# Optimization experiments

Measured on AMD Instinct MI355X. Metric: run time of the kernel, lower is better.

The kernel has to match this reference:

```python
import jax, jax.numpy as jnp
from jax import lax
import numpy as np

D_MODEL = 1024
BATCH = 2
SEQ = 8192
DEPTH = 1
DEC_BATCH = 128
DEC_SEQ = 8
PAST_LEN = 2048
PAGE_SIZE = 128

D_MIX = D_MODEL
HG_HEADS = 8
HG_DK = 64
HG_DV = 64
HG_QK = HG_HEADS * HG_DK
HG_WIDTH = HG_HEADS * HG_DV
HG_CHUNK = 64
SB_HEADS = 8
SB_DH = 64
SB_WIDTH = SB_HEADS * SB_DH
SB_QBLOCK = 128
SB_SCALE = SB_DH ** -0.5
SB_BIAS_INIT = -7.0
N_MEM = 256
CA_HEADS = 4
CA_DH = D_MODEL // CA_HEADS
D_FF = 2816
CONV_W = 3
RMS_EPS = 1e-6
D_IN = 2 * HG_QK + 2 * HG_WIDTH + 3 * SB_WIDTH


def rmsnorm(x, g):
    xf = x.astype(jnp.float32)
    y = xf * lax.rsqrt(jnp.mean(xf * xf, axis=-1, keepdims=True) + RMS_EPS)
    return (y * g.astype(jnp.float32)).astype(x.dtype)


def hgrn2_recurrence(q, logf, k, v, s0, chunk):
    n, t, h, dk = q.shape
    dv = v.shape[-1]
    nc = t // chunk

    def to_chunks(a):
        return a.reshape(n, nc, chunk, h, a.shape[-1]).transpose(1, 0, 2, 3, 4)

    causal = jnp.tril(jnp.ones((chunk, chunk), dtype=bool))[None, :, :, None, None]

    def step(s, inp):
        qc, lfc, kc, vc = inp
        b = jnp.cumsum(lfc, axis=1)
        o_inter = jnp.einsum('nthk,nhkv->nthv', qc * jnp.exp(b), s)
        diff = jnp.where(causal, b[:, :, None] - b[:, None, :], 0.0)
        decay = jnp.where(causal, jnp.exp(diff), 0.0)
        att = jnp.einsum('nthk,ntshk,nshk->nhts', qc, decay, kc)
        o_intra = jnp.einsum('nhts,nshv->nthv', att, vc)
        b_last = b[:, -1]
        s_new = jnp.exp(b_last)[..., None] * s + jnp.einsum(
            'nshk,nshv->nhkv', kc * jnp.exp(b_last[:, None] - b), vc)
        return s_new, o_inter + o_intra

    s_t, o = lax.scan(step, s0, (to_chunks(q), to_chunks(logf), to_chunks(k), to_chunks(v)))
    return o.transpose(1, 0, 2, 3, 4).reshape(n, t, h, dv), s_t


def sb_attend(q, k, v, bias, q_pos, k_pos):
    z = jnp.einsum('nqhd,nkhd->nhqk', q.astype(jnp.float32), k.astype(jnp.float32)) * SB_SCALE
    z = z + bias.astype(jnp.float32)[None, :, None, None]
    strict = (k_pos[None, :] < q_pos[:, None])[None, None]
    c = jnp.where(strict, jax.nn.log_sigmoid(-z), 0.0)
    later = lax.cumsum(c, axis=3, reverse=True) - c
    a = jnp.where(strict, jnp.exp(jax.nn.log_sigmoid(z) + later), 0.0)
    return jnp.einsum('nhqk,nkhd->nqhd', a, v.astype(jnp.float32))


def stick_breaking(q, k, v, bias, q_offset):
    n, t, h, d = q.shape
    qb = min(SB_QBLOCK, t)
    nb = t // qb
    k_pos = jnp.arange(k.shape[1])

    def one_block(i):
        q_blk = lax.dynamic_slice_in_dim(q, i * qb, qb, axis=1)
        q_pos = q_offset + i * qb + jnp.arange(qb)
        return sb_attend(q_blk, k, v, bias, q_pos, k_pos)

    o = lax.map(one_block, jnp.arange(nb))
    return o.transpose(1, 0, 2, 3, 4).reshape(n, t, h, d)


def token_mix(h, p, lb, s0, past_k, past_v, chunk):
    n, t, _ = h.shape
    f32 = jnp.float32
    proj = h @ p['w_in']
    sizes = [HG_QK, HG_QK, HG_WIDTH, HG_WIDTH, SB_WIDTH, SB_WIDTH, SB_WIDTH]
    cuts = [int(c) for c in np.cumsum(sizes)[:-1]]
    hq, hf, hi, hgate, sq, sk, sv = jnp.split(proj, cuts, axis=-1)
    q = hq.reshape(n, t, HG_HEADS, HG_DK).astype(f32)
    f = lb + (1.0 - lb) * jax.nn.sigmoid(hf.reshape(n, t, HG_HEADS, HG_DK).astype(f32))
    vin = hi.reshape(n, t, HG_HEADS, HG_DV).astype(f32)
    o_hg, s_t = hgrn2_recurrence(q, jnp.log(f), 1.0 - f, vin, s0.astype(f32), chunk)
    o_hg = o_hg * lax.rsqrt(jnp.mean(o_hg * o_hg, axis=-1, keepdims=True) + RMS_EPS)
    o_hg = o_hg.reshape(n, t, HG_WIDTH) * p['hg_norm'].astype(f32) * jax.nn.silu(hgate.astype(f32))
    qs = sq.reshape(n, t, SB_HEADS, SB_DH)
    ks = sk.reshape(n, t, SB_HEADS, SB_DH)
    vs = sv.reshape(n, t, SB_HEADS, SB_DH)
    if past_k is None:
        keys, vals, offset = ks, vs, 0
    else:
        keys = jnp.concatenate([past_k.astype(ks.dtype), ks], axis=1)
        vals = jnp.concatenate([past_v.astype(vs.dtype), vs], axis=1)
        offset = past_k.shape[1]
    o_sb = stick_breaking(qs, keys, vals, p['sb_bias'], offset).reshape(n, t, SB_WIDTH)
    mixed = jnp.concatenate([o_hg, o_sb], axis=-1).astype(h.dtype) @ p['w_o']
    return mixed, s_t, ks, vs


def cross_attend(h, mk, mv, p):
    n, t, _ = h.shape
    q = (h @ p['w_cq']).reshape(n, t, CA_HEADS, CA_DH)
    s = jnp.einsum('nthd,nmhd->nhtm', q.astype(jnp.float32), mk.astype(jnp.float32)) * (CA_DH ** -0.5)
    pr = jax.nn.softmax(s, axis=-1)
    o = jnp.einsum('nhtm,nmhd->nthd', pr, mv.astype(jnp.float32))
    return o.reshape(n, t, CA_HEADS * CA_DH).astype(h.dtype) @ p['w_co']


def conv_ffn(h, p, buf):
    t = h.shape[1]
    u = h @ p['w_up']
    ext = jnp.concatenate([buf.astype(u.dtype), u], axis=1)
    c = p['conv_b'] + sum(p['conv_w'][j] * ext[:, j:j + t] for j in range(CONV_W))
    gate, val = jnp.split(c, 2, axis=-1)
    y = (jax.nn.gelu(gate, approximate=True) * val) @ p['w_down']
    return y, ext[:, t:]


def layer_forward(x, p, lb, s0, past_k, past_v, buf, mk, mv, chunk):
    mixed, s_t, k_new, v_new = token_mix(rmsnorm(x, p['g_mix_pre']), p, lb, s0, past_k, past_v, chunk)
    x = x + rmsnorm(mixed, p['g_mix_post'])
    x = x + rmsnorm(cross_attend(rmsnorm(x, p['g_ca_pre']), mk, mv, p), p['g_ca_post'])
    y, buf_new = conv_ffn(rmsnorm(x, p['g_ffn_pre']), p, buf)
    x = x + rmsnorm(y, p['g_ffn_post'])
    return x, s_t, k_new, v_new, buf_new


def memory_kv(mem, g, w_ck, w_cv):
    n = mem.shape[0]
    mn = rmsnorm(mem, g)
    mk = (mn @ w_ck).reshape(n, N_MEM, CA_HEADS, CA_DH)
    mv = (mn @ w_cv).reshape(n, N_MEM, CA_HEADS, CA_DH)
    return mk, mv


def setup_inputs(seed: int = 0) -> dict:
    key = jax.random.key(seed)
    ks = jax.random.split(key, 32)
    f32 = jnp.float32

    def nrm(k, shape, scale):
        return jax.random.normal(k, shape, f32) * scale

    def gain(k, shape):
        return 1.0 + 0.1 * jax.random.normal(k, shape, f32)

    n_pages = PAST_LEN // PAGE_SIZE
    n_pool = (DEC_BATCH * n_pages * 5) // 4
    perm = jax.random.permutation(ks[0], n_pool)
    page_table = perm[:DEC_BATCH * n_pages].reshape(DEC_BATCH, n_pages).astype(jnp.int32)
    return {
        'x_prompt': nrm(ks[1], (BATCH, SEQ, D_MODEL), 1.0),
        'x_sample': nrm(ks[2], (DEC_BATCH, DEC_SEQ, D_MODEL), 1.0),
        'cache_sb_k': nrm(ks[3], (DEPTH, n_pool, PAGE_SIZE, SB_HEADS, SB_DH), 1.0),
        'cache_sb_v': nrm(ks[4], (DEPTH, n_pool, PAGE_SIZE, SB_HEADS, SB_DH), 1.0),
        'state_hgrn': nrm(ks[5], (DEPTH, DEC_BATCH, HG_HEADS, HG_DK, HG_DV), 0.5),
        'state_ffn_conv': nrm(ks[6], (DEPTH, DEC_BATCH, CONV_W - 1, 2 * D_FF), 1.0),
        'cache_mem_k': nrm(ks[7], (DEPTH, DEC_BATCH, N_MEM, CA_HEADS, CA_DH), 1.0),
        'cache_mem_v': nrm(ks[8], (DEPTH, DEC_BATCH, N_MEM, CA_HEADS, CA_DH), 1.0),
        'page_table': page_table,
        'mem_prompt': nrm(ks[9], (BATCH, N_MEM, D_MODEL), 1.0),
        'w_in': nrm(ks[10], (DEPTH, D_MODEL, D_IN), D_MODEL ** -0.5),
        'hg_norm': gain(ks[11], (DEPTH, HG_WIDTH)),
        'hg_lb': nrm(ks[12], (DEPTH + 1, HG_QK), 0.5),
        'sb_bias': SB_BIAS_INIT + nrm(ks[29], (DEPTH, SB_HEADS), 0.5),
        'w_o': nrm(ks[13], (DEPTH, D_MIX, D_MODEL), D_MIX ** -0.5),
        'g_mix_pre': gain(ks[14], (DEPTH, D_MODEL)),
        'g_mix_post': gain(ks[15], (DEPTH, D_MODEL)),
        'g_ca_pre': gain(ks[16], (DEPTH, D_MODEL)),
        'g_ca_post': gain(ks[17], (DEPTH, D_MODEL)),
        'g_mem': gain(ks[18], (DEPTH, D_MODEL)),
        'w_cq': nrm(ks[19], (DEPTH, D_MODEL, D_MODEL), D_MODEL ** -0.5),
        'w_ck': nrm(ks[20], (DEPTH, D_MODEL, D_MODEL), D_MODEL ** -0.5),
        'w_cv': nrm(ks[21], (DEPTH, D_MODEL, D_MODEL), D_MODEL ** -0.5),
        'w_co': nrm(ks[22], (DEPTH, D_MODEL, D_MODEL), D_MODEL ** -0.5),
        'g_ffn_pre': gain(ks[23], (DEPTH, D_MODEL)),
        'g_ffn_post': gain(ks[24], (DEPTH, D_MODEL)),
        'w_up': nrm(ks[25], (DEPTH, D_MODEL, 2 * D_FF), D_MODEL ** -0.5),
        'conv_w': nrm(ks[26], (DEPTH, CONV_W, 2 * D_FF), CONV_W ** -0.5),
        'conv_b': nrm(ks[27], (DEPTH, 2 * D_FF), 0.01),
        'w_down': nrm(ks[28], (DEPTH, D_FF, D_MODEL), D_FF ** -0.5),
    }


def reference(x_prompt, x_sample, cache_sb_k, cache_sb_v, state_hgrn, state_ffn_conv,
              cache_mem_k, cache_mem_v, page_table, mem_prompt,
              w_in, hg_norm, hg_lb, sb_bias, w_o, g_mix_pre, g_mix_post, g_ca_pre, g_ca_post, g_mem,
              w_cq, w_ck, w_cv, w_co, g_ffn_pre, g_ffn_post, w_up, conv_w, conv_b, w_down):
    n_prompt, seq_len, _ = x_prompt.shape
    n_dec, dec_len, _ = x_sample.shape
    n_pages = page_table.shape[1]
    past_len = n_pages * PAGE_SIZE
    lower_bounds = jnp.cumsum(jax.nn.softmax(hg_lb.astype(jnp.float32), axis=0), axis=0)

    yp, ys = x_prompt, x_sample
    kp_l, vp_l, sp_l, bp_l, mkp_l, mvp_l = [], [], [], [], [], []
    ks_l, vs_l, ss_l, bs_l = [], [], [], []
    for l in range(DEPTH):
        p = {'w_in': w_in[l], 'hg_norm': hg_norm[l], 'sb_bias': sb_bias[l], 'w_o': w_o[l],
             'g_mix_pre': g_mix_pre[l], 'g_mix_post': g_mix_post[l],
             'g_ca_pre': g_ca_pre[l], 'g_ca_post': g_ca_post[l],
             'w_cq': w_cq[l], 'w_co': w_co[l],
             'g_ffn_pre': g_ffn_pre[l], 'g_ffn_post': g_ffn_post[l],
             'w_up': w_up[l], 'conv_w': conv_w[l], 'conv_b': conv_b[l], 'w_down': w_down[l]}
        lb = lower_bounds[l].reshape(HG_HEADS, HG_DK)

        mk_p, mv_p = memory_kv(mem_prompt, g_mem[l], w_ck[l], w_cv[l])
        s0_p = jnp.zeros((n_prompt, HG_HEADS, HG_DK, HG_DV), jnp.float32)
        buf_p = jnp.zeros((n_prompt, CONV_W - 1, 2 * D_FF), x_prompt.dtype)
        yp, s_p, k_p, v_p, nb_p = layer_forward(yp, p, lb, s0_p, None, None, buf_p,
                                                mk_p, mv_p, min(HG_CHUNK, seq_len))

        past_k = cache_sb_k[l][page_table].reshape(n_dec, past_len, SB_HEADS, SB_DH)
        past_v = cache_sb_v[l][page_table].reshape(n_dec, past_len, SB_HEADS, SB_DH)
        ys, s_s, k_s, v_s, nb_s = layer_forward(ys, p, lb, state_hgrn[l], past_k, past_v,
                                                state_ffn_conv[l], cache_mem_k[l], cache_mem_v[l],
                                                dec_len)

        kp_l.append(k_p); vp_l.append(v_p); sp_l.append(s_p); bp_l.append(nb_p)
        mkp_l.append(mk_p); mvp_l.append(mv_p)
        ks_l.append(k_s); vs_l.append(v_s); ss_l.append(s_s); bs_l.append(nb_s)

    return (yp, ys,
            jnp.stack(kp_l), jnp.stack(vp_l), jnp.stack(sp_l), jnp.stack(bp_l),
            jnp.stack(mkp_l), jnp.stack(mvp_l),
            jnp.stack(ks_l), jnp.stack(vs_l), jnp.stack(ss_l), jnp.stack(bs_l))
```

## Files before the change

kernel.hip:

```cpp
#include <hip/hip_runtime.h>
#include <cstdio>
#include <cstdint>
namespace pg8 {
#define PG8_LAS __attribute__((address_space(3)))
typedef unsigned short bf16_t;
typedef short bf16x8 __attribute__((ext_vector_type(8)));
typedef float f32x4 __attribute__((ext_vector_type(4)));
typedef unsigned u32x4 __attribute__((ext_vector_type(4)));
constexpr int BM = 256, BK = 64, HALF = 128, HTB = HALF * BK * 2  , STAGE_BYTES = 8 * HTB, NXCD = 8, WGM = 8;

__host__ __device__ __forceinline__ int lds_byte(int r, int c) { const int st = (r >> 4) * 2 + (c >> 5), rr = r & 15, cc = c & 31, ob = rr * 64 + cc * 2; return st * 1024 + (ob ^ (((ob >> 9) & 1) << 5)); }
__host__ __device__ __forceinline__ void stage_rc(int b, int& R, int& C) { const int st = b / 1024, sb = b % 1024, swz = sb ^ (((sb >> 9) & 1) << 5); R = (st >> 1) * 16 + swz / 64; C = (st & 1) * 32 + (swz % 64) / 2; }
__host__ __device__ __forceinline__ int perm32(int rho) { const int n = rho >> 4, i = rho & 15; return 8 * (i >> 2) + 4 * n + (i & 3); }

struct Unit { int pm, pn; };
struct Gemm { const bf16_t* A; const bf16_t* Bt; int M, N, K; };

struct StaticOrder {
    int nM, nN, nwg, G, c;
    __host__ __device__ void init(int M, int N, int G_, int c_) { nM = M / BM; nN = N / BM; nwg = nM * nN; G = G_; c = c_; }
    __host__ __device__ bool next(int i, Unit& u) const {
        const long L = (long)i * G + c; if (L >= nwg) return false;
        int wgid = (int)L; { const int q = nwg / NXCD, r = nwg % NXCD, xcd = wgid % NXCD, off = wgid / NXCD; wgid = (xcd < r ? xcd * (q + 1) : r * (q + 1) + (xcd - r) * q) + off; }
        const int nig = WGM * nN, gid = wgid / nig, fm = gid * WGM, gsz = (nM - fm) < WGM ? (nM - fm) : WGM;
// ... 513 lines not shown
#pragma unroll
        for (int db = 0; db < 4; ++db) { const int d0 = h * HD + 16 * db + 4 * g; const v2u gw = *(const v2u*)(GH + row * HW + d0); const f32x4 gn = *(const f32x4*)(hgn + d0);
            const float g0 = bflo(gw.x), g1 = bfhi(gw.x), g2 = bflo(gw.y), g3 = bfhi(gw.y);
            v2u w; w.x = pk_bf16(o[db][0] * r * gn.x * (g0 / (1.f + __expf(-g0))), o[db][1] * r * gn.y * (g1 / (1.f + __expf(-g1))));
            w.y = pk_bf16(o[db][2] * r * gn.z * (g2 / (1.f + __expf(-g2))), o[db][3] * r * gn.w * (g3 / (1.f + __expf(-g3))));
            *(v2u*)(OMIX + row * DM + d0) = w; }
    }
    LDS_WAIT();
}
typedef float f32x16 __attribute__((ext_vector_type(16)));
constexpr int SB_RS = 72;
constexpr int SB_TILE = 64 * SB_RS;
__device__ __forceinline__ f32x16 mfma32(bf16x8s a, bf16x8s b, f32x16 c) { return __builtin_amdgcn_mfma_f32_32x32x16_bf16(a, b, c, 0, 0, 0); }
__device__ __forceinline__ int sb_crow(int r, int hi) { return (r & 3) + 8 * (r >> 2) + 4 * hi; }
__device__ __forceinline__ void sb_subtile(const LAS bf16* Kp, const LAS bf16* Vp, const bf16x8s (&qf)[4], float bias2, bool diag, int key0, int qpos, int hi, float& Cc, f32x16& o0, f32x16& o1) {
    f32x16 p;
#pragma unroll
    for (int r = 0; r < 16; ++r) p[r] = bias2;
#pragma unroll
    for (int ks = 0; ks < 4; ++ks) { const bf16x8s kf = *(const LAS bf16x8s*)(Kp + 16 * ks); p = mfma32(kf, qf[ks], p); }
    float E = 1.f;
#pragma unroll
    for (int r = 0; r < 16; ++r) { float u = __builtin_amdgcn_exp2f(p[r]); if (diag) u = (key0 + r < qpos) ? u : 0.f; const float tt = E * u; E += tt; p[r] = tt; }
    const float Ti = __builtin_amdgcn_rcpf(E), Tp = __shfl_xor(Ti, 32);
    const float G = Ti * (hi ? Cc : Cc * Tp);
    Cc = Cc * Ti * Tp;
#pragma unroll
    for (int r = 0; r < 16; ++r) p[r] *= G;
    bf16x8s pa[2];
#pragma unroll
    for (int s = 0; s < 2; ++s) { const v4u ww = {pk_bf16(p[8 * s], p[8 * s + 1]), pk_bf16(p[8 * s + 2], p[8 * s + 3]), pk_bf16(p[8 * s + 4], p[8 * s + 5]), pk_bf16(p[8 * s + 6], p[8 * s + 7])}; pa[s] = __builtin_bit_cast(bf16x8s, ww); }
#pragma unroll
    for (int s = 0; s < 2; ++s) {
        const LAS bf16* vb = Vp + 8 * s * SB_RS;
        const bf16x8s v0 = cat8(tr4(vb), tr4(vb + 4 * SB_RS)), v1 = cat8(tr4(vb + 32), tr4(vb + 4 * SB_RS + 32));
        o0 = mfma32(pa[s], v0, o0); o1 = mfma32(pa[s], v1, o1);
    }
}
constexpr int SBK_RS = 72, SBV_RS = 160;
constexpr int SBK_T = 128 * SBK_RS, SBV_T = 128 * SBV_RS;
template <bool MASK>
__device__ __forceinline__ void sb_weights(f32x16& p, int key0, int qpos, int hi, float& Cc, bf16x8s (&pa)[2]) {
    float E = 1.f;
#pragma unroll
    for (int r = 0; r < 16; ++r) { float u = __builtin_amdgcn_exp2f(p[r]); if (MASK) u = (key0 + r < qpos) ? u : 0.f; const float tt = E * u; E += tt; p[r] = tt; }
    const float Ti = __builtin_amdgcn_rcpf(E);
    const auto rr = __builtin_amdgcn_permlane32_swap(__float_as_uint(Ti), __float_as_uint(Ti), false, false);
    const float Tp = __uint_as_float(rr[0] == __float_as_uint(Ti) ? rr[1] : rr[0]);
    const float G = Ti * (hi ? Cc : Cc * Tp);
    Cc = Cc * Ti * Tp;
#pragma unroll
    for (int s = 0; s < 2; ++s) { const v4u ww = {pk_bf16(p[8 * s] * G, p[8 * s + 1] * G), pk_bf16(p[8 * s + 2] * G, p[8 * s + 3] * G), pk_bf16(p[8 * s + 4] * G, p[8 * s + 5] * G), pk_bf16(p[8 * s + 6] * G, p[8 * s + 7] * G)}; pa[s] = __builtin_bit_cast(bf16x8s, ww); }
}
__device__ __forceinline__ void sb_unit(const Ctx& C, int b, int h, int qb) {
    const bf16* SQ = (const bf16*)(C.ws + WS_SQ); const bf16* SK = (const bf16*)(C.ws + WS_SK); const bf16* SV = (const bf16*)(C.ws + WS_SV); bf16* OMIX = (bf16*)(C.ws + WS_OMIX);
    const int tid = C.tid, lane = C.lane, r32 = lane & 31, hi = lane >> 5, w = C.wave;
    const int q0 = qb * 256, qlo = q0 + 32 * w, qpos = qlo + r32;
    LAS bf16* Kl = (LAS bf16*)(C.lds + RING_OFF); LAS bf16* Vl = Kl + 2 * SBK_T;
    const float bias2 = ((const float*)C.in[I_SBB])[h] * LOG2E;
    bf16x8s qf[4];
#pragma unroll
    for (int ks = 0; ks < 4; ++ks) qf[ks] = *(const bf16x8s*)(SQ + (size_t)(b * SEQ + qpos) * HW + h * HD + 16 * ks + 8 * hi);
    const int srow = tid >> 3, sch = tid & 7;
    const bf16* gk = SK + (size_t)(b * SEQ + srow) * HW + h * HD + sch * 8; const bf16* gv = SV + (size_t)(b * SEQ + srow) * HW + h * HD + sch * 8;
    const int skoff = srow * SBK_RS + sch * 8, svoff = srow * SBV_RS + sch * 8;
    const int nt = (q0 + 256) / 128, sd = q0 / 32 + w;
    v4u rk[2], rv[2];
#pragma unroll
    for (int j = 0; j < 2; ++j) { rk[j] = *(const v4u*)(gk + (size_t)((nt - 1) * 128 + 64 * j) * HW); rv[j] = *(const v4u*)(gv + (size_t)((nt - 1) * 128 + 64 * j) * HW); }
#pragma unroll
    for (int j = 0; j < 2; ++j) { *(LAS v4u*)(Kl + skoff + 64 * j * SBK_RS) = rk[j]; *(LAS v4u*)(Vl + svoff + 64 * j * SBV_RS) = rv[j]; }
    asm volatile("" :: "v"(qf[0]), "v"(qf[1]), "v"(qf[2]), "v"(qf[3]));
    __syncthreads();
    f32x16 o0, o1;
#pragma unroll
    for (int r = 0; r < 16; ++r) { o0[r] = 0.f; o1[r] = 0.f; }
    float Cc = 1.f;
    const int kap = 16 * ((r32 >> 2) & 1) + (r32 & 3) + 4 * (r32 >> 3);
    const int koff = kap * SBK_RS + 8 * hi;
    const int gi = lane >> 4, i16 = lane & 15;
    const int voff = (16 * hi + (i16 >> 2)) * SBV_RS + 16 * (gi & 1) + (i16 & 3) * 4;
    f32x16 pinit;
#pragma unroll
    for (int r = 0; r < 16; ++r) pinit[r] = bias2;
#define SB_QK(dst, sub) do { const LAS bf16* kp_ = Kc + (sub) * 32 * SBK_RS + koff; bf16x8s kf_[4]; _Pragma("unroll") for (int ks = 0; ks < 4; ++ks) kf_[ks] = *(const LAS bf16x8s*)(kp_ + 16 * ks); \
        dst = mfma32(kf_[0], qf[0], pinit); dst = mfma32(kf_[1], qf[1], dst); dst = mfma32(kf_[2], qf[2], dst); dst = mfma32(kf_[3], qf[3], dst); } while (0)
#define SB_PV(sub) do { const LAS bf16* vb_ = Vc + (sub) * 32 * SBV_RS + voff; \
        const bf16x8s v00 = cat8(tr4(vb_), tr4(vb_ + 4 * SBV_RS)), v01 = cat8(tr4(vb_ + 32), tr4(vb_ + 4 * SBV_RS + 32)); \
        const bf16x8s v10 = cat8(tr4(vb_ + 8 * SBV_RS), tr4(vb_ + 12 * SBV_RS)), v11 = cat8(tr4(vb_ + 8 * SBV_RS + 32), tr4(vb_ + 12 * SBV_RS + 32)); \
        o0 = mfma32(pa[0], v00, o0); o1 = mfma32(pa[0], v01, o1); o0 = mfma32(pa[1], v10, o0); o1 = mfma32(pa[1], v11, o1); } while (0)
    int cur = 0;
    for (int T = nt - 1; T >= 0; --T) {
        if (T > 0) {
#pragma unroll
            for (int j = 0; j < 2; ++j) { rk[j] = *(const v4u*)(gk + (size_t)((T - 1) * 128 + 64 * j) * HW); rv[j] = *(const v4u*)(gv + (size_t)((T - 1) * 128 + 64 * j) * HW); }
        }
        const LAS bf16* Kc = Kl + cur * SBK_T; const LAS bf16* Vc = Vl + cur * SBV_T;
        const int top = sd - 4 * T;
        if (top >= 0) {
            const int hs = top < 3 ? top : 3;
            f32x16 pc, pn; bf16x8s pa[2];
            if (hs == 3) SB_QK(pc, 3); else if (hs == 2) SB_QK(pc, 2); else if (hs == 1) SB_QK(pc, 1); else SB_QK(pc, 0);
#pragma unroll
            for (int sub = 3; sub >= 0; --sub) {
                if (sub <= hs) {
                    if (sub > 0) SB_QK(pn, sub - 1);
                    const int key0 = 128 * T + 32 * sub + 16 * hi;
                    if (sub == top) sb_weights<true>(pc, key0, qpos, hi, Cc, pa); else sb_weights<false>(pc, key0, qpos, hi, Cc, pa);
                    SB_PV(sub);
                    if (sub > 0) pc = pn;
                }
            }
        }
        if (T > 0) {
#pragma unroll
            for (int j = 0; j < 2; ++j) { *(LAS v4u*)(Kl + (cur ^ 1) * SBK_T + skoff + 64 * j * SBK_RS) = rk[j]; *(LAS v4u*)(Vl + (cur ^ 1) * SBV_T + svoff + 64 * j * SBV_RS) = rv[j]; }
        }
        __syncthreads();
        cur ^= 1;
    }
#undef SB_QK
#undef SB_PV
    bf16* orow = OMIX + (size_t)(b * SEQ + qlo) * DM + HW + h * HD + r32;
#pragma unroll
    for (int r = 0; r < 16; ++r) { const int q = sb_crow(r, hi); orow[(size_t)q * DM] = f2bf(o0[r]); orow[(size_t)q * DM + 32] = f2bf(o1[r]); }
}
__device__ __forceinline__ void sb_prompt_phase(const Ctx& C) {
    const int G = gridDim.x, bid = blockIdx.x;
    const int vcu = (G % 8 == 0) ? (bid % 8) * (G / 8) + bid / 8 : bid;
    for (int p = vcu; p < NBATCH * NH * 16; p += G) {
        const int bh = p >> 4, s = p & 15;
        sb_unit(C, bh >> 3, bh & 7, 31 - s);
        sb_unit(C, bh >> 3, bh & 7, s);
    }
}

__device__ __forceinline__ void sbs_item(const Ctx& C, int n, int half) {
    const bf16* SQ = (const bf16*)(C.ws + WS_SQ); const bf16* SK = (const bf16*)(C.ws + WS_SK); const bf16* SV = (const bf16*)(C.ws + WS_SV);
    const float* ck = (const float*)C.in[I_CK]; const float* cv = (const float*)C.in[I_CV]; const int* pt = (const int*)C.in[I_PT];
    float* PO = (float*)(C.ws + WS_SBP); float* PC = PO + (size_t)NDEC * 2 * NH * TDEC * HD;
    const int lane = C.lane, r32 = lane & 31, hi = lane >> 5, h = C.wave;
    LAS bf16* Kt = (LAS bf16*)(C.lds + RING_OFF + C.wave * 9216); LAS bf16* Vt = Kt + 32 * SB_RS;
    const float bias2 = ((const float*)C.in[I_SBB])[h] * LOG2E;
    const int qpos = PAST + r32;
    bf16x8s qf[4];
#pragma unroll
    for (int ks = 0; ks < 4; ++ks) { qf[ks] = (bf16x8s){0, 0, 0, 0, 0, 0, 0, 0}; if (r32 < TDEC) qf[ks] = *(const bf16x8s*)(SQ + (size_t)(MP + n * TDEC + r32) * HW + h * HD + 16 * ks + 8 * hi); }
    f32x16 o0, o1;
#pragma unroll
    for (int r = 0; r < 16; ++r) { o0[r] = 0.f; o1[r] = 0.f; }
    float Cc = 1.f;
    const int kap = 16 * ((r32 >> 2) & 1) + (r32 & 3) + 4 * (r32 >> 3);
    const LAS bf16* Kp = Kt + kap * SB_RS + 8 * hi;
    const int gi = lane >> 4, i16 = lane & 15;
    const LAS bf16* Vp = Vt + (16 * hi + (i16 >> 2)) * SB_RS + 16 * (gi & 1) + (i16 & 3) * 4;
    const int srow = lane >> 4, sch = lane & 15;
    if (half == 1) {
#pragma unroll
        for (int it = 0; it < 8; ++it) { const int row = it * 4 + srow; v2u kw = {0u, 0u}, vw = {0u, 0u};
            if (row < TDEC) { kw = *(const v2u*)(SK + (size_t)(MP + n * TDEC + row) * HW + h * HD + sch * 4); vw = *(const v2u*)(SV + (size_t)(MP + n * TDEC + row) * HW + h * HD + sch * 4); }
            *(LAS v2u*)(Kt + row * SB_RS + sch * 4) = kw; *(LAS v2u*)(Vt + row * SB_RS + sch * 4) = vw; }
        LDS_WAIT();
        sb_subtile(Kp, Vp, qf, bias2, true, PAST + 16 * hi, qpos, hi, Cc, o0, o1);
        LDS_WAIT();
    }
    const int pg_hi = half ? NPAGES - 1 : NPAGES / 2 - 1, nsteps = (NPAGES / 2) * 4;
    f32x4 rk[8], rv[8];
    { const size_t base = (((size_t)pt[n * NPAGES + pg_hi] * PAGE + 96 + srow) * NH + h) * HD + sch * 4;
#pragma unroll
      for (int it = 0; it < 8; ++it) { rk[it] = *(const f32x4*)(ck + base + (size_t)it * 4 * NH * HD); rv[it] = *(const f32x4*)(cv + base + (size_t)it * 4 * NH * HD); } }
    for (int st = 0; st < nsteps; ++st) {
#pragma unroll
        for (int it = 0; it < 8; ++it) { const int row = it * 4 + srow;
            const v2u kw = {pk_bf16(rk[it].x, rk[it].y), pk_bf16(rk[it].z, rk[it].w)}, vw = {pk_bf16(rv[it].x, rv[it].y), pk_bf16(rv[it].z, rv[it].w)};
            *(LAS v2u*)(Kt + row * SB_RS + sch * 4) = kw; *(LAS v2u*)(Vt + row * SB_RS + sch * 4) = vw; }
        if (st + 1 < nsteps) { const int s2 = st + 1, pg = pg_hi - (s2 >> 2), sub = 3 - (s2 & 3);
            const size_t base = (((size_t)pt[n * NPAGES + pg] * PAGE + 32 * sub + srow) * NH + h) * HD + sch * 4;
#pragma unroll
            for (int it = 0; it < 8; ++it) { rk[it] = *(const f32x4*)(ck + base + (size_t)it * 4 * NH * HD); rv[it] = *(const f32x4*)(cv + base + (size_t)it * 4 * NH * HD); } }
        LDS_WAIT();
        sb_subtile(Kp, Vp, qf, bias2, false, 0, qpos, hi, Cc, o0, o1);
        LDS_WAIT();
    }
    float* po = PO + ((size_t)(n * 2 + half) * NH + h) * TDEC * HD;
#pragma unroll
    for (int r = 0; r < 4; ++r) { po[(r + 4 * hi) * HD + r32] = o0[r]; po[(r + 4 * hi) * HD + 32 + r32] = o1[r]; }
    if (lane < TDEC) PC[((size_t)(n * 2 + half) * NH + h) * TDEC + lane] = Cc;
}
__device__ __forceinline__ void sbs_phase(const Ctx& C) {
    for (int it = blockIdx.x; it < NDEC * 2; it += gridDim.x) sbs_item(C, it >> 1, it & 1);
}
__device__ __forceinline__ void sbs_combine(const Ctx& C) {
    const float* PO = (const float*)(C.ws + WS_SBP); const float* PC = PO + (size_t)NDEC * 2 * NH * TDEC * HD; bf16* OMIX = (bf16*)(C.ws + WS_OMIX);
    const int gt = C.gw * 64 + C.lane, ngt = C.ngw * 64;
    for (int e = gt; e < NDEC * NH * TDEC * HD; e += ngt) {
        const int d = e & 63, q = (e >> 6) & 7, h = (e >> 9) & 7, n = e >> 12;
        const size_t i1 = ((size_t)(n * 2 + 1) * NH + h) * TDEC + q, i0 = ((size_t)(n * 2) * NH + h) * TDEC + q;
        OMIX[(size_t)(MP + n * TDEC + q) * DM + HW + h * HD + d] = f2bf(PO[i1 * HD + d] + PC[i1] * PO[i0 * HD + d]);
    }
}
constexpr int CA_KRS = 264, CA_VRS = 288;
constexpr int CA_KT = 64 * CA_KRS, CA_VT = 64 * CA_VRS;
__device__ __forceinline__ void ca_unit(const Ctx& C, int b, int hh, int qblk) {
    const bf16* QCA = (const bf16*)(C.ws + WS_QCA); const bf16* MK = (const bf16*)(C.ws + WS_MK); const bf16* MV = (const bf16*)(C.ws + WS_MV); bf16* OCA = (bf16*)(C.ws + WS_OMIX);
    const int tid = C.tid, lane = C.lane, r32 = lane & 31, hi = lane >> 5, w = C.wave, gi = lane >> 4, i16 = lane & 15;
    LAS bf16* Kl = (LAS bf16*)(C.lds + RING_OFF); LAS bf16* Vl = Kl + 2 * CA_KT; LAS float* wsf = (LAS float*)(Vl + 2 * CA_VT) + w * 32;
    const size_t qrow = (size_t)b * SEQ + 256 * qblk + 32 * w;
    bf16x8s qf[16];
#pragma unroll
    for (int ks = 0; ks < 16; ++ks) qf[ks] = *(const bf16x8s*)(QCA + (qrow + r32) * DM + hh * CAD + 16 * ks + 8 * hi);
    const bf16* gk = MK + (size_t)(b * NMEM) * DM + hh * CAD; const bf16* gv = MV + (size_t)(b * NMEM) * DM + hh * CAD;
    v4u rg[4];
#define CA_LOAD(i) do { const bf16* src_ = ((i) < 4 ? gk : gv) + (size_t)(((i) & 3) * 64) * DM; _Pragma("unroll") for (int p_ = 0; p_ < 4; ++p_) { const int id_ = tid + 512 * p_; rg[p_] = *(const v4u*)(src_ + (size_t)(id_ >> 5) * DM + (id_ & 31) * 8); } } while (0)
#define CA_WRITE(i) do { _Pragma("unroll") for (int p_ = 0; p_ < 4; ++p_) { const int id_ = tid + 512 * p_; if ((i) < 4) *(LAS v4u*)(Kl + ((i) & 1) * CA_KT + (id_ >> 5) * CA_KRS + (id_ & 31) * 8) = rg[p_]; else *(LAS v4u*)(Vl + ((i) & 1) * CA_VT + (id_ >> 5) * CA_VRS + (id_ & 31) * 8) = rg[p_]; } } while (0)
    CA_LOAD(0); CA_WRITE(0); __syncthreads();
    f32x16 s[8];
#pragma unroll
    for (int j = 0; j < 8; ++j)
#pragma unroll
        for (int r = 0; r < 16; ++r) s[j][r] = 0.f;
#pragma unroll
    for (int kt = 0; kt < 4; ++kt) {
        if (kt < 3) CA_LOAD(kt + 1);
        const LAS bf16* Kc = Kl + (kt & 1) * CA_KT + r32 * CA_KRS + 8 * hi;
#pragma unroll
        for (int sub = 0; sub < 2; ++sub)
#pragma unroll
            for (int ks = 0; ks < 16; ++ks) { const bf16x8s kf = *(const LAS bf16x8s*)(Kc + sub * 32 * CA_KRS + 16 * ks); s[2 * kt + sub] = mfma32(kf, qf[ks], s[2 * kt + sub]); }
        if (kt < 3) { CA_WRITE(kt + 1); } __syncthreads();
    }
    float mx = s[0][0];
#pragma unroll
    for (int j = 0; j < 8; ++j)
#pragma unroll
        for (int r = 0; r < 16; ++r) mx = fmaxf(mx, s[j][r]);
    mx = fmaxf(mx, __shfl_xor(mx, 32));
    float l = 0.f;
#pragma unroll
    for (int j = 0; j < 8; ++j)
#pragma unroll
        for (int r = 0; r < 16; ++r) { s[j][r] = __builtin_amdgcn_exp2f(s[j][r] - mx); l += s[j][r]; }
    l += __shfl_xor(l, 32);
    if (hi == 0) wsf[r32] = l;
// ... 125 lines not shown
    for (int t = 0; t < T; ++t) {
        const size_t off = (size_t)(rowbase + t) * HW + h * HD + lane;
        const float fk = __expf(LF[off]), kk = 1.f - fk, qk = bf2f(QH[off]), vd = bf2f(VH[off]), g = bf2f(GH[off]);
        float o = 0.f;
#pragma unroll
        for (int k = 0; k < 64; ++k) { const float f_ = rdlane(fk, k), k_ = rdlane(kk, k), q_ = rdlane(qk, k); S[k] = f_ * S[k] + k_ * vd; o += S[k] * q_; }
        const float r = rsqrtf(wave_sum(o * o) * (1.f / HD) + RMS_EPS);
        OMIX[(size_t)(rowbase + t) * DM + h * HD + lane] = f2bf(o * r * gn * (g / (1.f + __expf(-g))));
    }
#pragma unroll
    for (int k = 0; k < 64; ++k) Sout[k * 64 + lane] = S[k];
}
template <bool SAMPLE>
__device__ __forceinline__ void sb_query(const Ctx& C, int row, int h, int nkeys, int seq  ) {
    const bf16* SQ = (const bf16*)(C.ws + WS_SQ); const bf16* SK = (const bf16*)(C.ws + WS_SK); const bf16* SV = (const bf16*)(C.ws + WS_SV);
    const float* ck = (const float*)C.in[I_CK]; const float* cv = (const float*)C.in[I_CV]; const int* pt = (const int*)C.in[I_PT];
    bf16* OMIX = (bf16*)(C.ws + WS_OMIX);
    const int lane = C.lane; const float bias2 = ((const float*)C.in[I_SBB])[h] * LOG2E;
    float q[64];
    { const v4u* qp = (const v4u*)(SQ + (size_t)row * HW + h * HD);
#pragma unroll
      for (int c = 0; c < 8; ++c) { const v4u w = qp[c]; q[8 * c] = bflo(w.x); q[8 * c + 1] = bfhi(w.x); q[8 * c + 2] = bflo(w.y); q[8 * c + 3] = bfhi(w.y); q[8 * c + 4] = bflo(w.z); q[8 * c + 5] = bfhi(w.z); q[8 * c + 6] = bflo(w.w); q[8 * c + 7] = bfhi(w.w); } }
    float Cc = 1.f, o = 0.f;
    for (int base = nkeys > 0 ? ((nkeys - 1) & ~63) : -1; base >= 0; base -= 64) {
        const int j = base + lane; const bool valid = j < nkeys; const int jc = valid ? j : nkeys - 1;
        float z = 0.f;
        if (SAMPLE && jc < PAST) {
            const float* kr = ck + (((size_t)pt[seq * NPAGES + (jc >> 7)] * PAGE + (jc & 127)) * NH + h) * HD;
#pragma unroll
            for (int c = 0; c < 16; ++c) { const f32x4 w = ((const f32x4*)kr)[c]; z += q[4 * c] * w.x + q[4 * c + 1] * w.y + q[4 * c + 2] * w.z + q[4 * c + 3] * w.w; }
        } else {
            const size_t krow = SAMPLE ? (size_t)(MP + seq * TDEC + (jc - PAST)) : (size_t)seq * SEQ + jc;
            const v4u* kr = (const v4u*)(SK + krow * HW + h * HD);
#pragma unroll
            for (int c = 0; c < 8; ++c) { const v4u w = kr[c]; z += q[8 * c] * bflo(w.x) + q[8 * c + 1] * bfhi(w.x) + q[8 * c + 2] * bflo(w.y) + q[8 * c + 3] * bfhi(w.y) + q[8 * c + 4] * bflo(w.z) + q[8 * c + 5] * bfhi(w.z) + q[8 * c + 6] * bflo(w.w) + q[8 * c + 7] * bfhi(w.w); }
        }
        const float u = valid ? exp2f(z + bias2) : 0.f;
        float incl = 1.f / (1.f + u);
#pragma unroll
        for (int off = 1; off < 64; off <<= 1) { const float y = __shfl_down(incl, off); if (lane + off < 64) incl *= y; }
        const float a = u * incl * Cc;
        Cc *= __shfl(incl, 0);
        const int nk = nkeys - base < 64 ? nkeys - base : 64;
        for (int jj = 0; jj < nk; ++jj) {
            const float aj = __shfl(a, jj); const int jk = base + jj; float vv;
            if (SAMPLE && jk < PAST) vv = cv[(((size_t)pt[seq * NPAGES + (jk >> 7)] * PAGE + (jk & 127)) * NH + h) * HD + lane];
            else { const size_t vrow = SAMPLE ? (size_t)(MP + seq * TDEC + (jk - PAST)) : (size_t)seq * SEQ + jk; vv = bf2f(SV[vrow * HW + h * HD + lane]); }
            o += aj * vv;
        }
    }
    OMIX[(size_t)row * DM + HW + h * HD + lane] = f2bf(o);
}
__device__ __forceinline__ void p2_mix1(const Ctx& C) {
    for (int rep = 0; rep < (PROBE_PH == 102 ? 2 : 1); ++rep) {
    for (int cid = C.gw; cid < NBATCH * NH * (SEQ / 64); cid += C.ngw) hgrn_h1(C, cid);
    const int w = C.gw, nw = C.ngw;
    for (int i = w; i < NDEC * NH; i += nw) { const int n = i / NH, h = i % NH; hgrn_chain(C, MP + n * TDEC, TDEC, h, (const float*)C.in[I_SH] + (size_t)i * 4096, C.out + O_HS + (size_t)i * 4096); }
    }
    __syncthreads();
    for (int rep = 0; rep < (PROBE_PH == 101 ? 2 : 1); ++rep) sbs_phase(C);
    __syncthreads();
    for (int rep = 0; rep < (PROBE_PH == 100 ? 2 : 1); ++rep) sb_prompt_phase(C);
}
__device__ __forceinline__ void p4_mix3(const Ctx& C) {
    for (int cid = C.gw; cid < NBATCH * NH * (SEQ / 64); cid += C.ngw) hgrn_h3(C, cid);
}

__device__ __forceinline__ void thin_row(const float* xin, const bf16* br, const float* gpost, float* xout, const float* gpre, bf16* hrow, int lane) {
    const f32x4* xr = (const f32x4*)xin + lane; const v2u* bp = (const v2u*)br + lane; const f32x4* gp = (const f32x4*)gpost + lane;
    f32x4 b[4]; float s = 0.f;
#pragma unroll
    for (int j = 0; j < 4; ++j) { const v2u w = bp[64 * j]; b[j] = (f32x4){bflo(w.x), bfhi(w.x), bflo(w.y), bfhi(w.y)}; s += (b[j].x * b[j].x + b[j].y * b[j].y) + (b[j].z * b[j].z + b[j].w * b[j].w); }
    const float r = rsqrtf(wave_sum(s) * (1.f / DM) + RMS_EPS);
    float s2 = 0.f;
#pragma unroll
    for (int j = 0; j < 4; ++j) { b[j] = xr[64 * j] + b[j] * r * gp[64 * j]; s2 += (b[j].x * b[j].x + b[j].y * b[j].y) + (b[j].z * b[j].z + b[j].w * b[j].w); }
    f32x4* xo = (f32x4*)xout + lane;
#pragma unroll
    for (int j = 0; j < 4; ++j) xo[64 * j] = b[j];
    if (hrow) {
        const float r2 = rsqrtf(wave_sum(s2) * (1.f / DM) + RMS_EPS); const f32x4* g2 = (const f32x4*)gpre + lane; v2u* o8 = (v2u*)hrow + lane;
#pragma unroll
        for (int j = 0; j < 4; ++j) { const f32x4 gg = g2[64 * j]; v2u w; w.x = pk_bf16(b[j].x * r2 * gg.x, b[j].y * r2 * gg.y); w.y = pk_bf16(b[j].z * r2 * gg.z, b[j].w * r2 * gg.w); o8[64 * j] = w; }
    }
}
template <int WHICH>
__device__ __forceinline__ void p_thin(const Ctx& C) {
    const bf16* BR = (const bf16*)(C.ws + WS_BR); bf16* H = (bf16*)(C.ws + WS_H);
    float* X1 = (float*)(C.ws + WS_X1); float* X2 = (float*)(C.ws + WS_X2);
    const float* gpost = (const float*)C.in[WHICH == 0 ? I_GMIXPOST : WHICH == 1 ? I_GCAPOST : I_GFFNPOST];
    const float* gpre = (const float*)C.in[WHICH == 0 ? I_GCAPRE : I_GFFNPRE];
    for (int m = C.gw; m < MT; m += C.ngw) {
        const float* xin; float* xout;
        if (WHICH == 0) { xin = m < MP ? (const float*)C.in[I_XP] + (size_t)m * DM : (const float*)C.in[I_XS] + (size_t)(m - MP) * DM; xout = X1 + (size_t)m * DM; }
        else if (WHICH == 1) { xin = X1 + (size_t)m * DM; xout = X2 + (size_t)m * DM; }
        else { xin = X2 + (size_t)m * DM; xout = m < MP ? C.out + O_YP + (size_t)m * DM : C.out + O_YS + (size_t)(m - MP) * DM; }
        thin_row(xin, BR + (size_t)m * DM, gpost, xout, gpre, WHICH == 2 ? nullptr : H + (size_t)m * DM, C.lane);
    }
}

__device__ __forceinline__ void p6_naive(const Ctx& C) {
    const bf16* QCA = (const bf16*)(C.ws + WS_QCA); const bf16* MK = (const bf16*)(C.ws + WS_MK); const bf16* MV = (const bf16*)(C.ws + WS_MV);
    const float* cmk = (const float*)C.in[I_MK]; const float* cmv = (const float*)C.in[I_MV]; bf16* OCA = (bf16*)(C.ws + WS_OMIX);
    const int lane = C.lane;
    for (int it = C.gw; it < MT * CAH; it += C.ngw) {
        const int row = it >> 2, h = it & 3;
        const v2u qw = *((const v2u*)(QCA + (size_t)row * DM + h * CAD) + lane);
        const float q0 = bflo(qw.x), q1 = bfhi(qw.x), q2 = bflo(qw.y), q3 = bfhi(qw.y);
        float mx = -1e30f, l = 0.f, o0 = 0.f, o1 = 0.f, o2 = 0.f, o3 = 0.f;
        for (int m = 0; m < NMEM; ++m) {
            float k0, k1, k2, k3, v0, v1, v2, v3;
            if (row < MP) { const size_t off = ((size_t)((row >> 13) * NMEM + m)) * DM + h * CAD; const v2u kw = *((const v2u*)(MK + off) + lane), vw = *((const v2u*)(MV + off) + lane);
                k0 = bflo(kw.x); k1 = bfhi(kw.x); k2 = bflo(kw.y); k3 = bfhi(kw.y); v0 = bflo(vw.x); v1 = bfhi(vw.x); v2 = bflo(vw.y); v3 = bfhi(vw.y); }
            else { const size_t off = ((size_t)(((row - MP) >> 3) * NMEM + m)) * DM + h * CAD; const f32x4 kw = *((const f32x4*)(cmk + off) + lane), vw = *((const f32x4*)(cmv + off) + lane);
                k0 = kw.x; k1 = kw.y; k2 = kw.z; k3 = kw.w; v0 = vw.x; v1 = vw.y; v2 = vw.z; v3 = vw.w; }
// ... 129 lines not shown
```

Measured before the change: 1.530 ms.

## Run prompt and sample stick-breaking attention concurrently via wave specialization

Splits each workgroup's waves into two roles. Waves 0-3 run prompt stick-breaking attention on 128-query blocks with a custom 4-wave LDS counter barrier. Waves 4-7 run the paged sample attention, each wave handling two heads. This replaces two sequential phases separated by a block-wide barrier. The intent is to overlap the memory-bound decode attention with the compute-bound prompt attention, at the cost of halving the waves per role, adding spin-wait barriers, and using smaller prompt tiles.

```diff
diff --git a/kernel.hip b/kernel.hip
--- a/kernel.hip
+++ b/kernel.hip
@@ -589,10 +589,16 @@
 #pragma unroll
     for (int s = 0; s < 2; ++s) { const v4u ww = {pk_bf16(p[8 * s] * G, p[8 * s + 1] * G), pk_bf16(p[8 * s + 2] * G, p[8 * s + 3] * G), pk_bf16(p[8 * s + 4] * G, p[8 * s + 5] * G), pk_bf16(p[8 * s + 6] * G, p[8 * s + 7] * G)}; pa[s] = __builtin_bit_cast(bf16x8s, ww); }
 }
-__device__ __forceinline__ void sb_unit(const Ctx& C, int b, int h, int qb) {
+__device__ __forceinline__ void grp4_barrier(volatile LAS unsigned* cnt, unsigned& target, int lane) {
+    target += 4u;
+    if (lane == 0) __hip_atomic_fetch_add((LAS unsigned*)cnt, 1u, __ATOMIC_RELAXED, __HIP_MEMORY_SCOPE_WORKGROUP);
+    while (*cnt < target) __builtin_amdgcn_s_sleep(1);
+    asm volatile("" ::: "memory");
+}
+__device__ __forceinline__ void sb_unit4(const Ctx& C, int b, int h, int qb, volatile LAS unsigned* gcnt, unsigned& gtarget) {
     const bf16* SQ = (const bf16*)(C.ws + WS_SQ); const bf16* SK = (const bf16*)(C.ws + WS_SK); const bf16* SV = (const bf16*)(C.ws + WS_SV); bf16* OMIX = (bf16*)(C.ws + WS_OMIX);
     const int tid = C.tid, lane = C.lane, r32 = lane & 31, hi = lane >> 5, w = C.wave;
-    const int q0 = qb * 256, qlo = q0 + 32 * w, qpos = qlo + r32;
+    const int q0 = qb * 128, qlo = q0 + 32 * w, qpos = qlo + r32;
     LAS bf16* Kl = (LAS bf16*)(C.lds + RING_OFF); LAS bf16* Vl = Kl + 2 * SBK_T;
     const float bias2 = ((const float*)C.in[I_SBB])[h] * LOG2E;
     bf16x8s qf[4];
@@ -601,14 +607,13 @@
     const int srow = tid >> 3, sch = tid & 7;
     const bf16* gk = SK + (size_t)(b * SEQ + srow) * HW + h * HD + sch * 8; const bf16* gv = SV + (size_t)(b * SEQ + srow) * HW + h * HD + sch * 8;
     const int skoff = srow * SBK_RS + sch * 8, svoff = srow * SBV_RS + sch * 8;
-    const int nt = (q0 + 256) / 128, sd = q0 / 32 + w;
-    v4u rk[2], rv[2];
-#pragma unroll
-    for (int j = 0; j < 2; ++j) { rk[j] = *(const v4u*)(gk + (size_t)((nt - 1) * 128 + 64 * j) * HW); rv[j] = *(const v4u*)(gv + (size_t)((nt - 1) * 128 + 64 * j) * HW); }
-#pragma unroll
-    for (int j = 0; j < 2; ++j) { *(LAS v4u*)(Kl + skoff + 64 * j * SBK_RS) = rk[j]; *(LAS v4u*)(Vl + svoff + 64 * j * SBV_RS) = rv[j]; }
+    const int nt = qb + 1, ntp = nt + (nt & 1), sd = q0 / 32 + w;
+    v4u rk[4], rv[4];
+#pragma unroll
+    for (int j = 0; j < 4; ++j) { rk[j] = *(const v4u*)(gk + (size_t)((ntp - 1) * 128 + 32 * j) * HW); rv[j] = *(const v4u*)(gv + (size_t)((ntp - 1) * 128 + 32 * j) * HW); }
+#pragma unroll
+    for (int j = 0; j < 4; ++j) { *(LAS v4u*)(Kl + skoff + 32 * j * SBK_RS) = rk[j]; *(LAS v4u*)(Vl + svoff + 32 * j * SBV_RS) = rv[j]; }
     asm volatile("" :: "v"(qf[0]), "v"(qf[1]), "v"(qf[2]), "v"(qf[3]));
-    __syncthreads();
     f32x16 o0, o1;
 #pragma unroll
     for (int r = 0; r < 16; ++r) { o0[r] = 0.f; o1[r] = 0.f; }
@@ -626,67 +631,72 @@
         const bf16x8s v00 = cat8(tr4(vb_), tr4(vb_ + 4 * SBV_RS)), v01 = cat8(tr4(vb_ + 32), tr4(vb_ + 4 * SBV_RS + 32)); \
         const bf16x8s v10 = cat8(tr4(vb_ + 8 * SBV_RS), tr4(vb_ + 12 * SBV_RS)), v11 = cat8(tr4(vb_ + 8 * SBV_RS + 32), tr4(vb_ + 12 * SBV_RS + 32)); \
         o0 = mfma32(pa[0], v00, o0); o1 = mfma32(pa[0], v01, o1); o0 = mfma32(pa[1], v10, o0); o1 = mfma32(pa[1], v11, o1); } while (0)
-    int cur = 0;
-    for (int T = nt - 1; T >= 0; --T) {
-        if (T > 0) {
-#pragma unroll
-            for (int j = 0; j < 2; ++j) { rk[j] = *(const v4u*)(gk + (size_t)((T - 1) * 128 + 64 * j) * HW); rv[j] = *(const v4u*)(gv + (size_t)((T - 1) * 128 + 64 * j) * HW); }
-        }
-        const LAS bf16* Kc = Kl + cur * SBK_T; const LAS bf16* Vc = Vl + cur * SBV_T;
-        const int top = sd - 4 * T;
-        if (top >= 0) {
-            const int hs = top < 3 ? top : 3;
-            f32x16 pc, pn; bf16x8s pa[2];
-            if (hs == 3) SB_QK(pc, 3); else if (hs == 2) SB_QK(pc, 2); else if (hs == 1) SB_QK(pc, 1); else SB_QK(pc, 0);
-#pragma unroll
-            for (int sub = 3; sub >= 0; --sub) {
-                if (sub <= hs) {
-                    if (sub > 0) SB_QK(pn, sub - 1);
-                    const int key0 = 128 * T + 32 * sub + 16 * hi;
-                    if (sub == top) sb_weights<true>(pc, key0, qpos, hi, Cc, pa); else sb_weights<false>(pc, key0, qpos, hi, Cc, pa);
-                    SB_PV(sub);
-                    if (sub > 0) pc = pn;
-                }
-            }
-        }
-        if (T > 0) {
-#pragma unroll
-            for (int j = 0; j < 2; ++j) { *(LAS v4u*)(Kl + (cur ^ 1) * SBK_T + skoff + 64 * j * SBK_RS) = rk[j]; *(LAS v4u*)(Vl + (cur ^ 1) * SBV_T + svoff + 64 * j * SBV_RS) = rv[j]; }
-        }
-        __syncthreads();
-        cur ^= 1;
-    }
+    v4u rk2[4], rv2[4];
+#define SB_ISSUE(RK, RV, t) do { _Pragma("unroll") for (int j = 0; j < 4; ++j) { RK[j] = *(const v4u*)(gk + (size_t)((t) * 128 + 32 * j) * HW); RV[j] = *(const v4u*)(gv + (size_t)((t) * 128 + 32 * j) * HW); } } while (0)
+#define SB_WRITE(RK, RV, bufi) do { _Pragma("unroll") for (int j = 0; j < 4; ++j) { *(LAS v4u*)(Kl + (bufi) * SBK_T + skoff + 32 * j * SBK_RS) = RK[j]; *(LAS v4u*)(Vl + (bufi) * SBV_T + svoff + 32 * j * SBV_RS) = RV[j]; } } while (0)
+#define SB_TILE(T, bufi) do { \
+        const LAS bf16* Kc = Kl + (bufi) * SBK_T; const LAS bf16* Vc = Vl + (bufi) * SBV_T; \
+        const int top = sd - 4 * (T); \
+        if (top >= 0) { \
+            const int hs = top < 3 ? top : 3; \
+            f32x16 pc, pn; bf16x8s pa[2]; \
+            if (hs == 3) SB_QK(pc, 3); else if (hs == 2) SB_QK(pc, 2); else if (hs == 1) SB_QK(pc, 1); else SB_QK(pc, 0); \
+            _Pragma("unroll") for (int sub = 3; sub >= 0; --sub) { \
+                if (sub <= hs) { \
+                    if (sub > 0) SB_QK(pn, sub - 1); \
+                    const int key0 = 128 * (T) + 32 * sub + 16 * hi; \
+                    if (sub == top) sb_weights<true>(pc, key0, qpos, hi, Cc, pa); else sb_weights<false>(pc, key0, qpos, hi, Cc, pa); \
+                    SB_PV(sub); \
+                    if (sub > 0) pc = pn; \
+                } } } } while (0)
+    SB_ISSUE(rk2, rv2, ntp - 2);
+    grp4_barrier(gcnt, gtarget, lane);
+    for (int k = 0; k < ntp; k += 2) {
+        { const int ti = ntp - 3 - k; SB_ISSUE(rk, rv, (ti > 0 ? ti : 0)); }
+        SB_TILE(ntp - 1 - k, 0);
+        SB_WRITE(rk2, rv2, 1);
+        grp4_barrier(gcnt, gtarget, lane);
+        { const int ti = ntp - 4 - k; SB_ISSUE(rk2, rv2, (ti > 0 ? ti : 0)); }
+        SB_TILE(ntp - 2 - k, 1);
+        SB_WRITE(rk, rv, 0);
+        grp4_barrier(gcnt, gtarget, lane);
+    }
+#undef SB_ISSUE
+#undef SB_WRITE
+#undef SB_TILE
 #undef SB_QK
 #undef SB_PV
     bf16* orow = OMIX + (size_t)(b * SEQ + qlo) * DM + HW + h * HD + r32;
 #pragma unroll
     for (int r = 0; r < 16; ++r) { const int q = sb_crow(r, hi); orow[(size_t)q * DM] = f2bf(o0[r]); orow[(size_t)q * DM + 32] = f2bf(o1[r]); }
 }
-__device__ __forceinline__ void sb_prompt_phase(const Ctx& C) {
+__device__ __forceinline__ void sb_prompt_role(const Ctx& C, volatile LAS unsigned* gcnt, unsigned rep) {
     const int G = gridDim.x, bid = blockIdx.x;
     const int vcu = (G % 8 == 0) ? (bid % 8) * (G / 8) + bid / 8 : bid;
-    for (int p = vcu; p < NBATCH * NH * 16; p += G) {
-        const int bh = p >> 4, s = p & 15;
-        sb_unit(C, bh >> 3, bh & 7, 31 - s);
-        sb_unit(C, bh >> 3, bh & 7, s);
-    }
-}
-
-__device__ __forceinline__ void sbs_item(const Ctx& C, int n, int half) {
+    unsigned gtarget = rep * 4u * 2u * 68u;
+    for (int p = vcu; p < NBATCH * NH * 32; p += G) {
+        const int bh = p >> 5, s = p & 31;
+        sb_unit4(C, bh >> 3, bh & 7, 63 - s, gcnt, gtarget);
+        sb_unit4(C, bh >> 3, bh & 7, s, gcnt, gtarget);
+    }
+}
+__device__ __forceinline__ void sbs_item4(const Ctx& C, int n, int half) {
     const bf16* SQ = (const bf16*)(C.ws + WS_SQ); const bf16* SK = (const bf16*)(C.ws + WS_SK); const bf16* SV = (const bf16*)(C.ws + WS_SV);
     const float* ck = (const float*)C.in[I_CK]; const float* cv = (const float*)C.in[I_CV]; const int* pt = (const int*)C.in[I_PT];
     float* PO = (float*)(C.ws + WS_SBP); float* PC = PO + (size_t)NDEC * 2 * NH * TDEC * HD;
-    const int lane = C.lane, r32 = lane & 31, hi = lane >> 5, h = C.wave;
-    LAS bf16* Kt = (LAS bf16*)(C.lds + RING_OFF + C.wave * 9216); LAS bf16* Vt = Kt + 32 * SB_RS;
-    const float bias2 = ((const float*)C.in[I_SBB])[h] * LOG2E;
+    const int lane = C.lane, r32 = lane & 31, hi = lane >> 5, ws = C.wave - 4, h0 = 2 * ws;
+    LAS bf16* Kt = (LAS bf16*)(C.lds + RING_OFF + 2 * (SBK_T + SBV_T) * 2) + ws * (2 * 32 * SB_RS); LAS bf16* Vt = Kt + 32 * SB_RS;
     const int qpos = PAST + r32;
-    bf16x8s qf[4];
-#pragma unroll
-    for (int ks = 0; ks < 4; ++ks) { qf[ks] = (bf16x8s){0, 0, 0, 0, 0, 0, 0, 0}; if (r32 < TDEC) qf[ks] = *(const bf16x8s*)(SQ + (size_t)(MP + n * TDEC + r32) * HW + h * HD + 16 * ks + 8 * hi); }
-    f32x16 o0, o1;
-#pragma unroll
-    for (int r = 0; r < 16; ++r) { o0[r] = 0.f; o1[r] = 0.f; }
-    float Cc = 1.f;
+    bf16x8s qf[2][4]; float bias2[2];
+#pragma unroll
+    for (int a = 0; a < 2; ++a) { bias2[a] = ((const float*)C.in[I_SBB])[h0 + a] * LOG2E;
+#pragma unroll
+        for (int ks = 0; ks < 4; ++ks) { qf[a][ks] = (bf16x8s){0, 0, 0, 0, 0, 0, 0, 0}; if (r32 < TDEC) qf[a][ks] = *(const bf16x8s*)(SQ + (size_t)(MP + n * TDEC + r32) * HW + (h0 + a) * HD + 16 * ks + 8 * hi); } }
+    f32x16 o0[2], o1[2]; float Cc[2] = {1.f, 1.f};
+#pragma unroll
+    for (int a = 0; a < 2; ++a)
+#pragma unroll
+        for (int r = 0; r < 16; ++r) { o0[a][r] = 0.f; o1[a][r] = 0.f; }
     const int kap = 16 * ((r32 >> 2) & 1) + (r32 & 3) + 4 * (r32 >> 3);
     const LAS bf16* Kp = Kt + kap * SB_RS + 8 * hi;
     const int gi = lane >> 4, i16 = lane & 15;
@@ -694,38 +704,48 @@
     const int srow = lane >> 4, sch = lane & 15;
     if (half == 1) {
 #pragma unroll
-        for (int it = 0; it < 8; ++it) { const int row = it * 4 + srow; v2u kw = {0u, 0u}, vw = {0u, 0u};
-            if (row < TDEC) { kw = *(const v2u*)(SK + (size_t)(MP + n * TDEC + row) * HW + h * HD + sch * 4); vw = *(const v2u*)(SV + (size_t)(MP + n * TDEC + row) * HW + h * HD + sch * 4); }
-            *(LAS v2u*)(Kt + row * SB_RS + sch * 4) = kw; *(LAS v2u*)(Vt + row * SB_RS + sch * 4) = vw; }
-        LDS_WAIT();
-        sb_subtile(Kp, Vp, qf, bias2, true, PAST + 16 * hi, qpos, hi, Cc, o0, o1);
-        LDS_WAIT();
-    }
-    const int pg_hi = half ? NPAGES - 1 : NPAGES / 2 - 1, nsteps = (NPAGES / 2) * 4;
+        for (int a = 0; a < 2; ++a) {
+#pragma unroll
+            for (int it = 0; it < 8; ++it) { const int row = it * 4 + srow; v2u kw = {0u, 0u}, vw = {0u, 0u};
+                if (row < TDEC) { kw = *(const v2u*)(SK + (size_t)(MP + n * TDEC + row) * HW + (h0 + a) * HD + sch * 4); vw = *(const v2u*)(SV + (size_t)(MP + n * TDEC + row) * HW + (h0 + a) * HD + sch * 4); }
+                *(LAS v2u*)(Kt + row * SB_RS + sch * 4) = kw; *(LAS v2u*)(Vt + row * SB_RS + sch * 4) = vw; }
+            LDS_WAIT();
+            sb_subtile(Kp, Vp, qf[a], bias2[a], true, PAST + 16 * hi, qpos, hi, Cc[a], o0[a], o1[a]);
+            LDS_WAIT();
+        }
+    }
+    const int pg_hi = half ? NPAGES - 1 : NPAGES / 2 - 1, nsteps = (NPAGES / 2) * 4 * 2;
     f32x4 rk[8], rv[8];
-    { const size_t base = (((size_t)pt[n * NPAGES + pg_hi] * PAGE + 96 + srow) * NH + h) * HD + sch * 4;
+    { const size_t base = (((size_t)pt[n * NPAGES + pg_hi] * PAGE + 96 + srow) * NH + h0) * HD + sch * 4;
 #pragma unroll
       for (int it = 0; it < 8; ++it) { rk[it] = *(const f32x4*)(ck + base + (size_t)it * 4 * NH * HD); rv[it] = *(const f32x4*)(cv + base + (size_t)it * 4 * NH * HD); } }
-    for (int st = 0; st < nsteps; ++st) {
-#pragma unroll
-        for (int it = 0; it < 8; ++it) { const int row = it * 4 + srow;
-            const v2u kw = {pk_bf16(rk[it].x, rk[it].y), pk_bf16(rk[it].z, rk[it].w)}, vw = {pk_bf16(rv[it].x, rv[it].y), pk_bf16(rv[it].z, rv[it].w)};
-            *(LAS v2u*)(Kt + row * SB_RS + sch * 4) = kw; *(LAS v2u*)(Vt + row * SB_RS + sch * 4) = vw; }
-        if (st + 1 < nsteps) { const int s2 = st + 1, pg = pg_hi - (s2 >> 2), sub = 3 - (s2 & 3);
-            const size_t base = (((size_t)pt[n * NPAGES + pg] * PAGE + 32 * sub + srow) * NH + h) * HD + sch * 4;
-#pragma unroll
-            for (int it = 0; it < 8; ++it) { rk[it] = *(const f32x4*)(ck + base + (size_t)it * 4 * NH * HD); rv[it] = *(const f32x4*)(cv + base + (size_t)it * 4 * NH * HD); } }
-        LDS_WAIT();
-        sb_subtile(Kp, Vp, qf, bias2, false, 0, qpos, hi, Cc, o0, o1);
-        LDS_WAIT();
-    }
-    float* po = PO + ((size_t)(n * 2 + half) * NH + h) * TDEC * HD;
-#pragma unroll
-    for (int r = 0; r < 4; ++r) { po[(r + 4 * hi) * HD + r32] = o0[r]; po[(r + 4 * hi) * HD + 32 + r32] = o1[r]; }
-    if (lane < TDEC) PC[((size_t)(n * 2 + half) * NH + h) * TDEC + lane] = Cc;
-}
-__device__ __forceinline__ void sbs_phase(const Ctx& C) {
-    for (int it = blockIdx.x; it < NDEC * 2; it += gridDim.x) sbs_item(C, it >> 1, it & 1);
+    for (int st = 0; st < nsteps; st += 2) {
+#pragma unroll
+        for (int a = 0; a < 2; ++a) {
+#pragma unroll
+            for (int it = 0; it < 8; ++it) { const int row = it * 4 + srow;
+                const v2u kw = {pk_bf16(rk[it].x, rk[it].y), pk_bf16(rk[it].z, rk[it].w)}, vw = {pk_bf16(rv[it].x, rv[it].y), pk_bf16(rv[it].z, rv[it].w)};
+                *(LAS v2u*)(Kt + row * SB_RS + sch * 4) = kw; *(LAS v2u*)(Vt + row * SB_RS + sch * 4) = vw; }
+            const int s2 = st + a + 1;
+            if (s2 < nsteps) { const int sg = s2 >> 1, pg = pg_hi - (sg >> 2), sub = 3 - (sg & 3);
+                const size_t base = (((size_t)pt[n * NPAGES + pg] * PAGE + 32 * sub + srow) * NH + h0 + (s2 & 1)) * HD + sch * 4;
+#pragma unroll
+                for (int it = 0; it < 8; ++it) { rk[it] = *(const f32x4*)(ck + base + (size_t)it * 4 * NH * HD); rv[it] = *(const f32x4*)(cv + base + (size_t)it * 4 * NH * HD); } }
+            LDS_WAIT();
+            sb_subtile(Kp, Vp, qf[a], bias2[a], false, 0, qpos, hi, Cc[a], o0[a], o1[a]);
+            LDS_WAIT();
+        }
+    }
+#pragma unroll
+    for (int a = 0; a < 2; ++a) {
+        float* po = PO + ((size_t)(n * 2 + half) * NH + h0 + a) * TDEC * HD;
+#pragma unroll
+        for (int r = 0; r < 4; ++r) { po[(r + 4 * hi) * HD + r32] = o0[a][r]; po[(r + 4 * hi) * HD + 32 + r32] = o1[a][r]; }
+        if (lane < TDEC) PC[((size_t)(n * 2 + half) * NH + h0 + a) * TDEC + lane] = Cc[a];
+    }
+}
+__device__ __forceinline__ void sbs_role(const Ctx& C) {
+    for (int it = blockIdx.x; it < NDEC * 2; it += gridDim.x) sbs_item4(C, it >> 1, it & 1);
 }
 __device__ __forceinline__ void sbs_combine(const Ctx& C) {
     const float* PO = (const float*)(C.ws + WS_SBP); const float* PC = PO + (size_t)NDEC * 2 * NH * TDEC * HD; bf16* OMIX = (bf16*)(C.ws + WS_OMIX);
@@ -957,15 +977,14 @@
     OMIX[(size_t)row * DM + HW + h * HD + lane] = f2bf(o);
 }
 __device__ __forceinline__ void p2_mix1(const Ctx& C) {
-    for (int rep = 0; rep < (PROBE_PH == 102 ? 2 : 1); ++rep) {
     for (int cid = C.gw; cid < NBATCH * NH * (SEQ / 64); cid += C.ngw) hgrn_h1(C, cid);
     const int w = C.gw, nw = C.ngw;
     for (int i = w; i < NDEC * NH; i += nw) { const int n = i / NH, h = i % NH; hgrn_chain(C, MP + n * TDEC, TDEC, h, (const float*)C.in[I_SH] + (size_t)i * 4096, C.out + O_HS + (size_t)i * 4096); }
-    }
+    volatile LAS unsigned* gcnt = (volatile LAS unsigned*)(C.lds + MISC_OFF) + 16;
+    if (C.tid == 0) *gcnt = 0u;
+    LDS_WAIT(); __syncthreads();
+    if (C.wave < 4) { sb_prompt_role(C, gcnt, 0u); if constexpr (PROBE_PH == 120) sb_prompt_role(C, gcnt, 1u); } else { sbs_role(C); if constexpr (PROBE_PH == 121) sbs_role(C); }
     __syncthreads();
-    for (int rep = 0; rep < (PROBE_PH == 101 ? 2 : 1); ++rep) sbs_phase(C);
-    __syncthreads();
-    for (int rep = 0; rep < (PROBE_PH == 100 ? 2 : 1); ++rep) sb_prompt_phase(C);
 }
 __device__ __forceinline__ void p4_mix3(const Ctx& C) {
     for (int cid = C.gw; cid < NBATCH * NH * (SEQ / 64); cid += C.ngw) hgrn_h3(C, cid);
```

After: 1.501 ms. Within noise of the previous version (-1.9%).
